# Kernel tuning notes

Measured on AMD Instinct MI355X. Metric: run time of the kernel, lower is better.

Reference implementation:

```python
import jax, jax.numpy as jnp
from jax import lax
import numpy as np

D_MODEL = 1024
BATCH = 8
SEQ = 8192
DEPTH = 2

GRID_W = 64
CTX_LEN = 256
N_BRANCH = 3
GLA_HEADS = 4
GLA_DK = 64
GLA_DV = 128
GLA_GATE_RANK = 16
GLA_GATE_NORM = 16.0
GLA_CHUNK = 64
MLA_HEADS = 8
MLA_Q_LORA = 256
MLA_KV_LORA = 128
MLA_NOPE = 64
MLA_ROPE = 32
MLA_DV = 64
ROPE_THETA = 10000.0
ROPE_FREQS = MLA_ROPE // 4
Q_BLOCK = 128
SC_W = 512
D_FF = 2816
NORM_EPS = 1e-6
IN_SIZES = (GLA_HEADS * GLA_DK, GLA_HEADS * GLA_DK, GLA_HEADS * GLA_DV, GLA_HEADS * GLA_DV,
            2 * GLA_GATE_RANK, MLA_Q_LORA, MLA_KV_LORA, MLA_ROPE, SC_W, SC_W, SC_W,
            N_BRANCH * D_MODEL)
IN_W = sum(IN_SIZES)


def rms_norm(x, g):
    xf = x.astype(jnp.float32)
    y = xf * lax.rsqrt(jnp.mean(xf * xf, axis=-1, keepdims=True) + NORM_EPS)
    return (y * g).astype(x.dtype)


def modulate(h, shift, scale):
    return h * (1.0 + scale) + shift


def flip(t):
    return jnp.flip(t, axis=1)


def split_proj(p):
    idx = np.cumsum(IN_SIZES)[:-1].tolist()
    return jnp.split(p, idx, axis=-1)


def dwconv3(u, w):
    L = u.shape[1]
    up = jnp.pad(u, ((0, 0), (1, 1), (0, 0)))
    return up[:, 0:L] * w[0] + up[:, 1:L + 1] * w[1] + up[:, 2:L + 2] * w[2]


def axial_rope(rows):
    row = jnp.repeat(jnp.arange(rows, dtype=jnp.float32), GRID_W)
    col = jnp.tile(jnp.arange(GRID_W, dtype=jnp.float32), rows)
    inv = ROPE_THETA ** (-jnp.arange(ROPE_FREQS, dtype=jnp.float32) / ROPE_FREQS)
    ang = jnp.stack([row[:, None] * inv, col[:, None] * inv], axis=1)
    return jnp.cos(ang), jnp.sin(ang)


def apply_rope(x, cos, sin):
    xr = x.reshape(x.shape[:-1] + (2, 2, ROPE_FREQS)).astype(jnp.float32)
    x0, x1 = xr[..., 0, :], xr[..., 1, :]
    out = jnp.stack([x0 * cos - x1 * sin, x1 * cos + x0 * sin], axis=-2)
    return out.reshape(x.shape).astype(x.dtype)


def gla_heads(t, dh):
    return t.reshape(t.shape[0], t.shape[1], GLA_HEADS, dh)


def gla_log_decay(lr, w2, b2):
    z = (lr @ w2 + b2).astype(jnp.float32)
    return gla_heads(jax.nn.log_sigmoid(z) / GLA_GATE_NORM, GLA_DK)


def gla_chunked(q, k, v, log_a, s0):
    B, L, H, DK = q.shape
    DV = v.shape[-1]
    nc = L // GLA_CHUNK
    to_chunks = lambda t: t.reshape(B, nc, GLA_CHUNK, H, t.shape[-1])
    qc, kc, vc = to_chunks(q), to_chunks(k), to_chunks(v)
    b = jnp.cumsum(to_chunks(log_a).astype(jnp.float32), axis=2)
    b_last = b[:, :, -1:]
    q_in = qc * jnp.exp(b)
    k_in = kc * jnp.exp(-b)
    k_st = kc * jnp.exp(b_last - b)
    lower = jnp.tril(jnp.ones((GLA_CHUNK, GLA_CHUNK), dtype=bool))
    a_intra = jnp.where(lower, jnp.einsum('bnihd,bnjhd->bnhij', q_in, k_in), 0.0)
    o_intra = jnp.einsum('bnhij,bnjhv->bnihv', a_intra, vc)
    u = jnp.einsum('bnjhd,bnjhv->bnhdv', k_st, vc)
    decay = jnp.exp(b_last[:, :, 0])

    def step(s, xs):
        q_n, d_n, u_n = xs
        o_n = jnp.einsum('bihd,bhdv->bihv', q_n, s)
        return d_n[..., None] * s + u_n, o_n

    s_fin, o_inter = lax.scan(step, s0.astype(jnp.float32),
                              (q_in.swapaxes(0, 1), decay.swapaxes(0, 1), u.swapaxes(0, 1)))
    o = o_intra + o_inter.swapaxes(0, 1)
    return o.reshape(B, L, H, DV).astype(v.dtype), s_fin


def gla_final_state(k, v, log_a):
    b = jnp.cumsum(log_a.astype(jnp.float32), axis=1)
    return jnp.einsum('blhd,blhv->bhdv', k * jnp.exp(b[:, -1:] - b), v)


def gla_branch(q_a, k_a, v_a, r_a, alr, lp, s_f0, s_b0):
    B, L = q_a.shape[:2]
    q = gla_heads(q_a, GLA_DK) * GLA_DK ** -0.5
    k = gla_heads(k_a, GLA_DK)
    v = gla_heads(v_a, GLA_DV)
    lr_f, lr_b = jnp.split(alr, 2, axis=-1)
    la_f = gla_log_decay(lr_f, lp['w_gk2'][0], lp['b_gk2'][0])
    la_b = gla_log_decay(lr_b, lp['w_gk2'][1], lp['b_gk2'][1])
    o_f, _ = gla_chunked(q, k, v, la_f, s_f0)
    o_b, _ = gla_chunked(flip(q), flip(k), flip(v), flip(la_b), s_b0)
    o = rms_norm(o_f + flip(o_b), lp['gla_norm_g'].reshape(GLA_HEADS, GLA_DV))
    return (o.reshape(B, L, GLA_HEADS * GLA_DV) * jax.nn.silu(r_a)) @ lp['w_br_a']


def mla_q(cq, lp, rope):
    B, L = cq.shape[:2]
    q = (rms_norm(cq, lp['mla_q_norm_g']) @ lp['w_uq']).reshape(B, L, MLA_HEADS, MLA_NOPE + MLA_ROPE)
    if rope is not None:
        q_rope = apply_rope(q[..., MLA_NOPE:], rope[0][:, None], rope[1][:, None])
        q = jnp.concatenate([q[..., :MLA_NOPE], q_rope], axis=-1)
    return q * (MLA_NOPE + MLA_ROPE) ** -0.5


def mla_kv(ckv, kr, lp, rope):
    B, L = ckv.shape[:2]
    kv = (rms_norm(ckv, lp['mla_kv_norm_g']) @ lp['w_ukv']).reshape(B, L, MLA_HEADS, MLA_NOPE + MLA_DV)
    k_nope, v = kv[..., :MLA_NOPE], kv[..., MLA_NOPE:]
    if rope is not None:
        kr = apply_rope(kr, rope[0], rope[1])
    k_rope = jnp.broadcast_to(kr[:, :, None, :], (B, L, MLA_HEADS, MLA_ROPE))
    return jnp.concatenate([k_nope, k_rope], axis=-1), v


def softmax_attend(q, k, v):
    s = jnp.einsum('bqhd,bkhd->bhqk', q, k).astype(jnp.float32)
    p = jax.nn.softmax(s, axis=-1).astype(v.dtype)
    return jnp.einsum('bhqk,bkhv->bqhv', p, v)


def blocked_attend(q, k, v):
    B, L, H, Dq = q.shape
    qb = q.reshape(B, L // Q_BLOCK, Q_BLOCK, H, Dq).swapaxes(0, 1)
    o = lax.map(lambda qq: softmax_attend(qq, k, v), qb)
    return o.swapaxes(0, 1).reshape(B, L, H, v.shape[-1])


def short_conv_branch(sb, sc, sx, lp):
    return (sb * dwconv3(sc * sx, lp['sc_w'])) @ lp['w_br_c']


def merge_branches(y_a, y_b, y_c, gates, lp):
    g_a, g_b, g_c = jnp.split(jax.nn.sigmoid(gates), N_BRANCH, axis=-1)
    return (g_a * y_a + g_b * y_b + g_c * y_c) @ lp['w_o']


def context_memory(proj_c, lp):
    _, k_a, v_a, _, alr, _, ckv, kr, _, _, _, _ = split_proj(proj_c)
    k = gla_heads(k_a, GLA_DK)
    v = gla_heads(v_a, GLA_DV)
    lr_f, lr_b = jnp.split(alr, 2, axis=-1)
    s_f = gla_final_state(k, v, gla_log_decay(lr_f, lp['w_gk2'][0], lp['b_gk2'][0]))
    s_b = gla_final_state(flip(k), flip(v), flip(gla_log_decay(lr_b, lp['w_gk2'][1], lp['b_gk2'][1])))
    k_m, v_m = mla_kv(ckv, kr, lp, None)
    return (k_m, v_m, s_f, s_b)


def latent_mixers(proj, lp, rope, mem):
    k_ctx, v_ctx, s_f, s_b = mem
    q_a, k_a, v_a, r_a, alr, cq, ckv, kr, sb, sc, sx, gates = split_proj(proj)
    y_a = gla_branch(q_a, k_a, v_a, r_a, alr, lp, s_f, s_b)
    q = mla_q(cq, lp, rope)
    k, v = mla_kv(ckv, kr, lp, rope)
    o = blocked_attend(q, jnp.concatenate([k, k_ctx], axis=1), jnp.concatenate([v, v_ctx], axis=1))
    y_b = o.reshape(o.shape[0], o.shape[1], MLA_HEADS * MLA_DV) @ lp['w_br_b']
    y_c = short_conv_branch(sb, sc, sx, lp)
    return merge_branches(y_a, y_b, y_c, gates, lp)


def context_mixers(proj_c, lp, mem):
    k_ctx, v_ctx, _, _ = mem
    q_a, k_a, v_a, r_a, alr, cq, _, _, sb, sc, sx, gates = split_proj(proj_c)
    zero = jnp.zeros((proj_c.shape[0], GLA_HEADS, GLA_DK, GLA_DV), jnp.float32)
    y_a = gla_branch(q_a, k_a, v_a, r_a, alr, lp, zero, zero)
    o = softmax_attend(mla_q(cq, lp, None), k_ctx, v_ctx)
    y_b = o.reshape(o.shape[0], o.shape[1], MLA_HEADS * MLA_DV) @ lp['w_br_b']
    y_c = short_conv_branch(sb, sc, sx, lp)
    return merge_branches(y_a, y_b, y_c, gates, lp)


def conv_ffn(h, lp):
    g = dwconv3(h @ lp['w_ffn_gate'], lp['ffn_conv_w']) + lp['ffn_conv_b']
    return (jax.nn.silu(g) * (h @ lp['w_ffn_up'])) @ lp['w_ffn_down']


def setup_inputs(seed: int = 0) -> dict:
    key = jax.random.key(seed)
    ks = iter(jax.random.split(key, 32))

    def nrm(shape, scale):
        return jax.random.normal(next(ks), shape, jnp.float32) * scale

    def gain(shape):
        return 1.0 + nrm(shape, 0.05)

    L = DEPTH
    D = D_MODEL
    return {
        'x': nrm((BATCH, SEQ, D), 1.0),
        'c': nrm((BATCH, D), 1.0),
        'ctx': nrm((BATCH, CTX_LEN, D), 1.0),
        'c_ctx': nrm((D,), 1.0),
        'w_ada': nrm((L, D, 6 * D), 0.5 * D ** -0.5),
        'b_ada': nrm((L, 6 * D), 0.02),
        'norm1_g': gain((L, D)),
        'w_in': nrm((L, D, IN_W), D ** -0.5),
        'w_gk2': nrm((L, 2, GLA_GATE_RANK, GLA_HEADS * GLA_DK), GLA_GATE_RANK ** -0.5),
        'b_gk2': nrm((L, 2, GLA_HEADS * GLA_DK), 0.1),
        'gla_norm_g': gain((L, GLA_HEADS * GLA_DV)),
        'mla_q_norm_g': gain((L, MLA_Q_LORA)),
        'w_uq': nrm((L, MLA_Q_LORA, MLA_HEADS * (MLA_NOPE + MLA_ROPE)), MLA_Q_LORA ** -0.5),
        'mla_kv_norm_g': gain((L, MLA_KV_LORA)),
        'w_ukv': nrm((L, MLA_KV_LORA, MLA_HEADS * (MLA_NOPE + MLA_DV)), MLA_KV_LORA ** -0.5),
        'sc_w': nrm((L, 3, SC_W), 3 ** -0.5),
        'w_br_a': nrm((L, GLA_HEADS * GLA_DV, D), (GLA_HEADS * GLA_DV) ** -0.5),
        'w_br_b': nrm((L, MLA_HEADS * MLA_DV, D), (MLA_HEADS * MLA_DV) ** -0.5),
        'w_br_c': nrm((L, SC_W, D), SC_W ** -0.5),
        'w_o': nrm((L, D, D), D ** -0.5),
        'norm2_g': gain((L, D)),
        'w_ffn_gate': nrm((L, D, D_FF), D ** -0.5),
        'w_ffn_up': nrm((L, D, D_FF), D ** -0.5),
        'ffn_conv_w': nrm((L, 3, D_FF), 3 ** -0.5),
        'ffn_conv_b': nrm((L, D_FF), 0.02),
        'w_ffn_down': nrm((L, D_FF, D), D_FF ** -0.5),
        'final_norm_g': gain((D,)),
    }


def reference(x, c, ctx, c_ctx, w_ada, b_ada, norm1_g, w_in, w_gk2, b_gk2, gla_norm_g,
              mla_q_norm_g, w_uq, mla_kv_norm_g, w_ukv, sc_w, w_br_a, w_br_b, w_br_c, w_o,
              norm2_g, w_ffn_gate, w_ffn_up, ffn_conv_w, ffn_conv_b, w_ffn_down, final_norm_g):
    rows = x.shape[1] // GRID_W
    rope = axial_rope(rows)
    xc = ctx
    for l in range(DEPTH):
        last = l == DEPTH - 1
        lp = {
            'w_gk2': w_gk2[l], 'b_gk2': b_gk2[l], 'gla_norm_g': gla_norm_g[l],
            'mla_q_norm_g': mla_q_norm_g[l], 'w_uq': w_uq[l],
            'mla_kv_norm_g': mla_kv_norm_g[l], 'w_ukv': w_ukv[l], 'sc_w': sc_w[l],
            'w_br_a': w_br_a[l], 'w_br_b': w_br_b[l], 'w_br_c': w_br_c[l], 'w_o': w_o[l],
            'w_ffn_gate': w_ffn_gate[l], 'w_ffn_up': w_ffn_up[l], 'ffn_conv_w': ffn_conv_w[l],
            'ffn_conv_b': ffn_conv_b[l], 'w_ffn_down': w_ffn_down[l],
        }
        mod = jax.nn.silu(c) @ w_ada[l] + b_ada[l]
        mod_c = jax.nn.silu(c_ctx) @ w_ada[l] + b_ada[l]
        sh1, sc1, g1, sh2, sc2, g2 = jnp.split(mod[:, None, :], 6, axis=-1)
# ... rest of the reference not shown
```

## Files before the change

kernel.hip:

```cpp
#include <hip/hip_runtime.h>
#include <hip/hip_cooperative_groups.h>
#include <cstdio>
#include <cstdint>
namespace cg = cooperative_groups;

typedef unsigned short u16;
typedef __attribute__((ext_vector_type(8))) short bf16x8;
typedef __attribute__((ext_vector_type(4))) float f32x4;
typedef __attribute__((ext_vector_type(16))) float f32x16;

#ifndef SINGLE_LAUNCH
#define SINGLE_LAUNCH 1
#endif

constexpr int DM = 1024, SEQ = 8192, CTXL = 256, NBATCH = 8, INW = 6592, INWP = 6656, DFF = 2816;
constexpr int C_QA = 0, C_KA = 256, C_VA = 512, C_RA = 1024, C_ALR = 1536, C_CQ = 1568, C_CKV = 1824,
              C_KR = 1952, C_SB = 1984, C_SC = 2496, C_SX = 3008, C_GATE = 3520;
constexpr int NKEY = SEQ + CTXL;
constexpr int NCHUNK = NKEY / 64;
constexpr float EPS = 1e-6f;
constexpr int LDS_BYTES = 65536 + 256;
constexpr int SLOT_OFF = 65536;
constexpr int NPH_PER = 11;
constexpr int NBG = 4;
// ... 284 lines not shown
    }
    *(uint4*)(dst + (size_t)(n0 + n) * K + k0 + k8) = o;
  }
}

__device__ void sincos_d(double a, double& s, double& c) {
  const double k = rint(a * 0.6366197723675814);
  double r = fma(-k, 1.5707963267948966, a);
  r = fma(-k, 6.123233995736766e-17, r);
  const int q = ((int)k) & 3;
  const double r2 = r * r;
  const double sp = r * (1.0 + r2 * (-1.0 / 6 + r2 * (1.0 / 120 + r2 * (-1.0 / 5040 + r2 * (1.0 / 362880 + r2 * (-1.0 / 39916800 + r2 * (1.0 / 6227020800.0)))))));
  const double cp = 1.0 + r2 * (-0.5 + r2 * (1.0 / 24 + r2 * (-1.0 / 720 + r2 * (1.0 / 40320 + r2 * (-1.0 / 3628800 + r2 * (1.0 / 479001600.0 + r2 * (-1.0 / 87178291200.0)))))));
  s = (q == 0) ? sp : (q == 1) ? cp : (q == 2) ? -sp : -cp;
  c = (q == 0) ? cp : (q == 1) ? -sp : (q == 2) ? -cp : sp;
}

constexpr int CV_WIN = 0, CV_UQ = 1664, CV_UKV = 1712, CV_BRA = 1744, CV_BRB = 1872, CV_BRC = 2000,
              CV_WO = 2128, CV_GATE = 2384, CV_UP = 3088, CV_DN = 3792, CV_LAYER = 4496;
constexpr int P0_CONV = 2 * CV_LAYER, P0_ADA = 2 * 192, P0_TOTAL = P0_CONV + P0_ADA + 1;

__device__ void phase0(const Params& p, int* ctr) {
  run_q8(ctr, QA_CNT(P0_TOTAL), [&](int q_, int j_) {
    const int it = QA_ID(q_, j_);
    const int tid = TIDX;
    if (it < P0_CONV) {
      const int l = it / CV_LAYER, j = it % CV_LAYER;
      u16* wl = p.wt + (size_t)l * W_LAYER;
      if (j < CV_UQ)       { const int jj = j - CV_WIN;  conv_tile(p.in[7] + (size_t)l * 1024 * INW, 1024, INW, wl + W_IN, nullptr, jj / 104, jj % 104); }
      else if (j < CV_UKV) { const int jj = j - CV_UQ;   conv_tile(p.in[12] + (size_t)l * 256 * 768, 256, 768, wl + W_UQ, p.in[11] + l * 256, jj / 12, jj % 12); }
      else if (j < CV_BRA) { const int jj = j - CV_UKV;  conv_tile(p.in[14] + (size_t)l * 128 * 1024, 128, 1024, wl + W_UKV, p.in[13] + l * 128, jj / 16, jj % 16); }
      else if (j < CV_BRB) { const int jj = j - CV_BRA;  conv_tile(p.in[16] + (size_t)l * 512 * 1024, 512, 1024, wl + W_BRA, nullptr, jj / 16, jj % 16); }
      else if (j < CV_BRC) { const int jj = j - CV_BRB;  conv_tile(p.in[17] + (size_t)l * 512 * 1024, 512, 1024, wl + W_BRB, nullptr, jj / 16, jj % 16); }
      else if (j < CV_WO)  { const int jj = j - CV_BRC;  conv_tile(p.in[18] + (size_t)l * 512 * 1024, 512, 1024, wl + W_BRC, nullptr, jj / 16, jj % 16); }
      else if (j < CV_GATE){ const int jj = j - CV_WO;   conv_tile(p.in[19] + (size_t)l * 1024 * 1024, 1024, 1024, wl + W_O, nullptr, jj / 16, jj % 16); }
      else if (j < CV_UP)  { const int jj = j - CV_GATE; conv_tile(p.in[21] + (size_t)l * 1024 * DFF, 1024, DFF, wl + W_GU, nullptr, jj / 44, jj % 44); }
      else if (j < CV_DN)  { const int jj = j - CV_UP;   conv_tile(p.in[22] + (size_t)l * 1024 * DFF, 1024, DFF, wl + W_GU + (size_t)DFF * 1024, nullptr, jj / 44, jj % 44); }
      else                 { const int jj = j - CV_DN;   conv_tile(p.in[25] + (size_t)l * DFF * 1024, DFF, 1024, wl + W_DN, nullptr, jj / 16, jj % 16); }
    } else if (it < P0_CONV + P0_ADA) {
      const int a = it - P0_CONV, l = a / 192, cg_ = a % 192;
      float* sc = (float*)smem;
      float* red = sc + 9 * 1024;
      for (int e = tid; e < 9 * 1024; e += 256) {
        const int v = e >> 10, k = e & 1023;
        const float cv = (v < 8) ? p.in[1][v * 1024 + k] : p.in[3][k];
        sc[e] = cv / (1.f + expf(-cv));
      }
      __syncthreads();
      const int kg = tid >> 5, cn = tid & 31;
      const float* wa = p.in[4] + (size_t)l * 1024 * 6144 + cg_ * 32 + cn;
      float a0 = 0, a1 = 0, a2 = 0, a3 = 0, a4 = 0, a5 = 0, a6 = 0, a7 = 0, a8 = 0;
#pragma unroll 8
      for (int i = 0; i < 128; ++i) {
        const int k = kg + 8 * i;
        const float w = wa[(size_t)k * 6144];
        a0 += sc[k] * w; a1 += sc[1024 + k] * w; a2 += sc[2048 + k] * w; a3 += sc[3072 + k] * w;
        a4 += sc[4096 + k] * w; a5 += sc[5120 + k] * w; a6 += sc[6144 + k] * w; a7 += sc[7168 + k] * w;
        a8 += sc[8192 + k] * w;
      }
      float* rr = red + kg * 288 + cn;
      rr[0] = a0; rr[32] = a1; rr[64] = a2; rr[96] = a3; rr[128] = a4; rr[160] = a5; rr[192] = a6; rr[224] = a7; rr[256] = a8;
      __syncthreads();
      for (int e = tid; e < 288; e += 256) {
        float s = 0.f;
#pragma unroll
        for (int g8 = 0; g8 < 8; ++g8) s += red[g8 * 288 + e];
        const int v = e >> 5, n = cg_ * 32 + (e & 31);
        p.mod[((size_t)l * 9 + v) * 6144 + n] = s + p.in[5][l * 6144 + n];
      }
    } else {
      for (int e = tid; e < 1024; e += 256) {
        const int pos = e >> 3, f = e & 7;
        const float inv = (f == 0) ? 1.0f : (f == 1) ? 0.31622776601683794f : (f == 2) ? 0.1f : (f == 3) ? 0.031622776601683794f
                        : (f == 4) ? 0.01f : (f == 5) ? 0.0031622776601683794f : (f == 6) ? 0.001f : 0.00031622776601683794f;
        const float ang = (float)pos * inv;
        double s, c; sincos_d((double)ang, s, c);
        p.rope[e * 2] = (float)c; p.rope[e * 2 + 1] = (float)s;
      }
    }
  });
}

__device__ void phase_norm(const Params& p, int l, int g, int which, int* ctr) {
  const int nitems = RG / 16;
  const float* gam = (which == 0 ? p.in[6] : p.in[20]) + l * DM;
  const int shoff = which == 0 ? 0 : 3072, scoff = which == 0 ? 1024 : 4096;
  const int from_input = (which == 0 && l == 0);
  for (int it = blockIdx.x; it < nitems; it += gridDim.x) {
    const int lane = TIDX & 63, wid = TIDX >> 6;
    const int r0 = it * 16 + wid * 4;
    const float* xr = xsrc_row_ptr(p, g, r0, from_input);
    const float* mrow = p.mod + ((size_t)l * 9 + mod_index(p, g, r0)) * 6144;
    float4 v[4][4], gg[4], sh[4], sc[4];
#pragma unroll
    for (int rr = 0; rr < 4; ++rr)
#pragma unroll
      for (int i = 0; i < 4; ++i) v[rr][i] = *(const float4*)(xr + (size_t)rr * DM + lane * 4 + i * 256);
#pragma unroll
    for (int i = 0; i < 4; ++i) {
      const int c = lane * 4 + i * 256;
      gg[i] = *(const float4*)(gam + c); sh[i] = *(const float4*)(mrow + shoff + c); sc[i] = *(const float4*)(mrow + scoff + c);
    }
#pragma unroll
    for (int rr = 0; rr < 4; ++rr) {
      float ss = 0.f;
#pragma unroll
      for (int i = 0; i < 4; ++i)
        ss += v[rr][i].x * v[rr][i].x + v[rr][i].y * v[rr][i].y + v[rr][i].z * v[rr][i].z + v[rr][i].w * v[rr][i].w;
      ss = wave_sum(ss);
      const float rstd = rsqrtf(ss * (1.f / 1024.f) + EPS);
#pragma unroll
      for (int i = 0; i < 4; ++i) {
        const int c = lane * 4 + i * 256;
        uint2 o;
        o.x = pack2(v[rr][i].x * rstd * gg[i].x * (1.f + sc[i].x) + sh[i].x, v[rr][i].y * rstd * gg[i].y * (1.f + sc[i].y) + sh[i].y);
        o.y = pack2(v[rr][i].z * rstd * gg[i].z * (1.f + sc[i].z) + sh[i].z, v[rr][i].w * rstd * gg[i].w * (1.f + sc[i].w) + sh[i].w);
        *(uint2*)(p.h + (size_t)(r0 + rr) * DM + c) = o;
      }
    }
  }
}

__device__ void phase_proj(const Params& p, int l, int* ctr) {
  const int MT = RG / 128, NT = INWP / 128;
  const u16* W = p.wt + (size_t)l * W_LAYER + W_IN;
  run_q8(ctr, GEMM_CNT(MT, NT), [&](int q_, int j_) {
    int mt, nt; tile_order(j_, mlo(q_ + 1, MT) - mlo(q_, MT), NT, mt, nt); mt += mlo(q_, MT);
    f32x4 acc[4][4];
    gemm_core<4>(p.h + (size_t)mt * 128 * DM, DM, W + (size_t)nt * 128 * DM, DM, DM, acc);
    EPI_VARS
    uint2 o[4][4];
#pragma unroll
    for (int wi = 0; wi < 4; ++wi)
#pragma unroll
      for (int xi = 0; xi < 4; ++xi) {
        o[wi][xi].x = pack2(acc[wi][xi][0], acc[wi][xi][1]); o[wi][xi].y = pack2(acc[wi][xi][2], acc[wi][xi][3]);
      }
    if (nt * 128 + wc_ * 64 < INW)
      store_tile_bf16<4>(o, p.proj + (size_t)(mt * 128 + wr_ * 64) * INW + nt * 128 + wc_ * 64, INW);
  });
}

__device__ void postproj_rows(const Params& p, int l, int it) {
  const int lane = TIDX & 63, wid = TIDX >> 6;
  const float* scw = p.in[15] + (size_t)l * 3 * 512;
  for (int rr = 0; rr < 4; ++rr) {
    const int r = it * 16 + wid * 4 + rr;
    int bl, pos, isctx; rowinfo(r, NBG, bl, pos, isctx);
    const u16* pr = p.proj + (size_t)r * INW;
    const int Lr = isctx ? CTXL : SEQ;
    const int c0 = lane * 8;
    const uint2 u_cq = *(const uint2*)(pr + C_CQ + lane * 4);
    const unsigned u_ckv = *(const unsigned*)(pr + C_CKV + lane * 2);
    const u16 u_kr = pr[C_KR + (lane & 31)];
    const uint4 sb = *(const uint4*)(pr + C_SB + c0);
    const uint4 sc1 = *(const uint4*)(pr + C_SC + c0);
    const uint4 sx1 = *(const uint4*)(pr + C_SX + c0);
    uint4 sc0 = make_uint4(0, 0, 0, 0), sx0 = sc0, sc2 = sc0, sx2 = sc0;
    if (pos > 0) { sc0 = *(const uint4*)(pr - INW + C_SC + c0); sx0 = *(const uint4*)(pr - INW + C_SX + c0); }
    if (pos < Lr - 1) { sc2 = *(const uint4*)(pr + INW + C_SC + c0); sx2 = *(const uint4*)(pr + INW + C_SX + c0); }
    {
      const uint2 u = u_cq;
      const float a = bflo(u.x), b = bfhi(u.x), c = bflo(u.y), d = bfhi(u.y);
      float ss = wave_sum(a * a + b * b + c * c + d * d);
      if (lane == 0) p.rstdq[r] = rsqrtf(ss * (1.f / 256.f) + EPS);
    }
    {
// ... 273 lines not shown
  run_q8(ctr, QA_CNT(n_scan + n_q + n_kv), [&](int q_, int j_) {
    const int it = QA_ID(q_, j_);
    if (it < n_scan) gla_scan(p, it);
    else if (it < n_scan + n_q) q_tile(p, l, it - n_scan);
    else kv_tile(p, l, it - n_scan - n_q);
  });
}

__device__ __forceinline__ bf16x8 pack8(const f32x16& a, int o) {
  union { bf16x8 v; unsigned u[4]; } r;
  r.u[0] = pack2(a[o + 0], a[o + 1]); r.u[1] = pack2(a[o + 2], a[o + 3]);
  r.u[2] = pack2(a[o + 4], a[o + 5]); r.u[3] = pack2(a[o + 6], a[o + 7]);
  return r.v;
}
__device__ __forceinline__ bf16x8 ld2x8(const u16* p0) {
  union { bf16x8 v; uint2 u[2]; } r;
  r.u[0] = *(const uint2*)p0; r.u[1] = *(const uint2*)(p0 + 8);
  return r.v;
}

__device__ void attn_item(const Params& p, int it) {
  const int tid = TIDX, lane = tid & 63, wid = tid >> 6, l31 = lane & 31, hh = lane >> 5;
  const int qb = it % 66, bh = it / 66, h = bh & 7, bl = bh >> 3;
  const int r0 = qb < 64 ? bl * SEQ + qb * 128 : NBG * SEQ + bl * CTXL + (qb - 64) * 128;
  const int kt0 = qb < 64 ? 0 : 128;
  const int nkt = NCHUNK - kt0;
  constexpr int KROW = 208, VROW = 144, BUFB = 64 * KROW + 64 * VROW;
  bf16x8 qf[6];
  {
    const u16* qp = p.q + (size_t)(r0 + 32 * wid + l31) * 768 + h * 96 + 8 * hh;
#pragma unroll
    for (int s = 0; s < 6; ++s) qf[s] = *(const bf16x8*)(qp + 16 * s);
  }
  const u16* kbase = p.kf + (size_t)bh * NKEY * 96;
  const u16* vbase = p.vt + (size_t)bh * 64 * NKEY;
  uint4 kr0, kr1, kr2, vr0, vr1;
  const int kdst0 = (tid / 12) * KROW + (tid % 12) * 16;
  const int kdst1 = ((tid + 256) / 12) * KROW + ((tid + 256) % 12) * 16;
  const int kdst2 = ((tid + 512) / 12) * KROW + ((tid + 512) % 12) * 16;
  const int vdst0 = 64 * KROW + (tid >> 3) * VROW + (tid & 7) * 16;
  const int vdst1 = vdst0 + 32 * VROW;
  const int vsrc0 = (tid >> 3) * NKEY + (tid & 7) * 8;
  const int vsrc1 = vsrc0 + 32 * NKEY;
  {
    const u16* kp = kbase + (size_t)kt0 * 64 * 96 + tid * 8;
    kr0 = *(const uint4*)(kp); kr1 = *(const uint4*)(kp + 2048); kr2 = *(const uint4*)(kp + 4096);
    vr0 = *(const uint4*)(vbase + vsrc0 + kt0 * 64); vr1 = *(const uint4*)(vbase + vsrc1 + kt0 * 64);
    *(uint4*)(smem + kdst0) = kr0; *(uint4*)(smem + kdst1) = kr1; *(uint4*)(smem + kdst2) = kr2;
    *(uint4*)(smem + vdst0) = vr0; *(uint4*)(smem + vdst1) = vr1;
  }
  __builtin_amdgcn_s_waitcnt(0x0F70);
  __syncthreads();
  f32x16 oacc[2];
#pragma unroll
  for (int e = 0; e < 16; ++e) { oacc[0][e] = 0.f; oacc[1][e] = 0.f; }
  float m_run = -1e30f, l_run = 0.f;
  for (int t = 0; t < nkt; ++t) {
    const int cur = t & 1;
    {
      const int tn = kt0 + min(t + 1, nkt - 1);
      const u16* kp = kbase + (size_t)tn * 64 * 96 + tid * 8;
      kr0 = *(const uint4*)(kp); kr1 = *(const uint4*)(kp + 2048); kr2 = *(const uint4*)(kp + 4096);
      vr0 = *(const uint4*)(vbase + vsrc0 + tn * 64); vr1 = *(const uint4*)(vbase + vsrc1 + tn * 64);
    }
    __builtin_amdgcn_sched_barrier(0);
    const char* Kl = smem + cur * BUFB;
    const char* Vl = Kl + 64 * KROW;
    f32x16 sacc[2];
#pragma unroll
    for (int kb = 0; kb < 2; ++kb) {
#pragma unroll
      for (int e = 0; e < 16; ++e) sacc[kb][e] = 0.f;
#pragma unroll
      for (int s = 0; s < 6; ++s) {
        const bf16x8 a = *(const bf16x8*)(Kl + (32 * kb + l31) * KROW + 32 * s + 16 * hh);
        sacc[kb] = __builtin_amdgcn_mfma_f32_32x32x16_bf16(a, qf[s], sacc[kb], 0, 0, 0);
      }
    }
    float mx = sacc[0][0];
#pragma unroll
    for (int e = 1; e < 16; ++e) mx = fmaxf(mx, sacc[0][e]);
#pragma unroll
    for (int e = 0; e < 16; ++e) mx = fmaxf(mx, sacc[1][e]);
    mx = fmaxf(mx, __shfl_xor(mx, 32));
    const float m_new = fmaxf(m_run, mx);
    const float alpha = __builtin_amdgcn_exp2f(m_run - m_new);
    m_run = m_new;
    float ps = 0.f;
#pragma unroll
    for (int kb = 0; kb < 2; ++kb)
#pragma unroll
      for (int e = 0; e < 16; ++e) { const float pv = __builtin_amdgcn_exp2f(sacc[kb][e] - m_new); sacc[kb][e] = pv; ps += pv; }
    l_run = l_run * alpha + ps;
#pragma unroll
    for (int e = 0; e < 16; ++e) { oacc[0][e] *= alpha; oacc[1][e] *= alpha; }
#pragma unroll
    for (int kb = 0; kb < 2; ++kb)
#pragma unroll
      for (int s2 = 0; s2 < 2; ++s2) {
        const bf16x8 pfr = pack8(sacc[kb], 8 * s2);
#pragma unroll
        for (int dt = 0; dt < 2; ++dt) {
          const bf16x8 a = ld2x8((const u16*)(Vl + (32 * dt + l31) * VROW) + 32 * kb + 16 * s2 + 4 * hh);
          oacc[dt] = __builtin_amdgcn_mfma_f32_32x32x16_bf16(a, pfr, oacc[dt], 0, 0, 0);
        }
      }
    __builtin_amdgcn_sched_barrier(0);
    {
      char* nb = smem + (cur ^ 1) * BUFB;
      *(uint4*)(nb + kdst0) = kr0; *(uint4*)(nb + kdst1) = kr1; *(uint4*)(nb + kdst2) = kr2;
      *(uint4*)(nb + vdst0) = vr0; *(uint4*)(nb + vdst1) = vr1;
    }
    __syncthreads();
  }
  l_run += __shfl_xor(l_run, 32);
  const float inv = 1.f / l_run;
  u16* op = p.h + (size_t)RG * 512 + (size_t)(r0 + 32 * wid + l31) * 512 + h * 64;
#pragma unroll
  for (int dt = 0; dt < 2; ++dt)
#pragma unroll
    for (int gq_ = 0; gq_ < 4; ++gq_) {
      const int dv0 = 32 * dt + 8 * gq_ + 4 * hh;
      uint2 o;
      o.x = pack2(oacc[dt][4 * gq_ + 0] * inv, oacc[dt][4 * gq_ + 1] * inv);
      o.y = pack2(oacc[dt][4 * gq_ + 2] * inv, oacc[dt][4 * gq_ + 3] * inv);
      *(uint2*)(op + dv0) = o;
    }
}

__device__ void gla_out(const Params& p, int l, int it) {
  const int tid = TIDX, lane = tid & 63, wid = tid >> 6, l31 = lane & 31, hh = lane >> 5;
  const int bl = it / (NCHUNK * 4), rem = it % (NCHUNK * 4), cidx = rem >> 2, h = rem & 3;
  const int r0 = chunk_row(bl, cidx, NBG);
  u16* tiles = (u16*)smem;
  u16* vT = (u16*)(smem + 36864);
  float* part = (float*)(smem + 55296);
  {
    const int t = tid >> 2, c16 = (tid & 3) * 16;
#pragma unroll
    for (int a = 0; a < 4; ++a) {
      const u16* src = p.gq + (size_t)a * RG * 256 + (size_t)(r0 + t) * 256 + h * 64 + c16;
      const uint4 u0 = *(const uint4*)src, u1 = *(const uint4*)(src + 8);
      u16* d = tiles + a * 4608 + t * 72 + c16;
      *(uint4*)d = u0; *(uint4*)(d + 8) = u1;
    }
    const int dvc = (tid & 3) * 32;
    const u16* vp = p.proj + (size_t)(r0 + t) * INW + C_VA + h * 128 + dvc;
#pragma unroll
    for (int i = 0; i < 4; ++i) {
      const uint4 vv = *(const uint4*)(vp + i * 8);
      u16* dst = vT + (size_t)(dvc + i * 8) * 72 + t;
      dst[0] = (u16)(vv.x & 0xffff); dst[72] = (u16)(vv.x >> 16);
      dst[144] = (u16)(vv.y & 0xffff); dst[216] = (u16)(vv.y >> 16);
      dst[288] = (u16)(vv.z & 0xffff); dst[360] = (u16)(vv.z >> 16);
      dst[432] = (u16)(vv.w & 0xffff); dst[504] = (u16)(vv.w >> 16);
    }
  }
  const int itl = wid & 1, dvh = wid >> 1;
  const size_t cb = ((size_t)(bl * NCHUNK + cidx) * 4 + h) * 2;
  bf16x8 sfr[2][2][4];
#pragma unroll
  for (int dir = 0; dir < 2; ++dir)
#pragma unroll
    for (int dt = 0; dt < 2; ++dt)
#pragma unroll
      for (int s4 = 0; s4 < 4; ++s4)
        sfr[dir][dt][s4] = *(const bf16x8*)(p.ss + (cb + dir) * 8192 + (64 * dvh + 32 * dt + l31) * 64 + 16 * s4 + 8 * hh);
  __syncthreads();
  f32x16 oacc[2];
#pragma unroll
  for (int e = 0; e < 16; ++e) { oacc[0][e] = 0.f; oacc[1][e] = 0.f; }
#pragma unroll
  for (int dir = 0; dir < 2; ++dir) {
    const u16* Qt = tiles + (dir * 2) * 4608;
    const u16* Kt = tiles + (dir * 2 + 1) * 4608;
    bf16x8 qfr[4];
#pragma unroll
    for (int s = 0; s < 4; ++s) qfr[s] = *(const bf16x8*)(Qt + (32 * itl + l31) * 72 + 16 * s + 8 * hh);
    f32x16 aacc[2];
#pragma unroll
    for (int jt = 0; jt < 2; ++jt) {
#pragma unroll
      for (int e = 0; e < 16; ++e) aacc[jt][e] = 0.f;
#pragma unroll
      for (int s = 0; s < 4; ++s) {
        const bf16x8 a = *(const bf16x8*)(Kt + (32 * jt + l31) * 72 + 16 * s + 8 * hh);
        aacc[jt] = __builtin_amdgcn_mfma_f32_32x32x16_bf16(a, qfr[s], aacc[jt], 0, 0, 0);
      }
      const int i_tok = 32 * itl + l31;
#pragma unroll
      for (int e = 0; e < 16; ++e) {
        const int j_tok = 32 * jt + (e & 3) + 8 * (e >> 2) + 4 * hh;
        const bool keep = dir ? (j_tok >= i_tok) : (j_tok <= i_tok);
        if (!keep) aacc[jt][e] = 0.f;
      }
    }
#pragma unroll
    for (int dt = 0; dt < 2; ++dt) {
      const int dvrow = 64 * dvh + 32 * dt + l31;
#pragma unroll
      for (int jt = 0; jt < 2; ++jt)
#pragma unroll
        for (int s2 = 0; s2 < 2; ++s2) {
          const bf16x8 pfr = pack8(aacc[jt], 8 * s2);
          const bf16x8 a = ld2x8(vT + dvrow * 72 + 32 * jt + 16 * s2 + 4 * hh);
          oacc[dt] = __builtin_amdgcn_mfma_f32_32x32x16_bf16(a, pfr, oacc[dt], 0, 0, 0);
        }
#pragma unroll
      for (int s = 0; s < 4; ++s) {
        oacc[dt] = __builtin_amdgcn_mfma_f32_32x32x16_bf16(sfr[dir][dt][s], qfr[s], oacc[dt], 0, 0, 0);
      }
    }
  }
  float ss = 0.f;
#pragma unroll
  for (int e = 0; e < 16; ++e) ss += oacc[0][e] * oacc[0][e] + oacc[1][e] * oacc[1][e];
  ss += __shfl_xor(ss, 32);
  if (hh == 0) part[wid * 32 + l31] = ss;
  __syncthreads();
  const float totss = part[wid * 32 + l31] + part[(wid ^ 2) * 32 + l31];
  const float rstd = rsqrtf(totss * (1.f / 128.f) + EPS);
  const int r = r0 + 32 * itl + l31;
  const float* gam = p.in[10] + l * 512 + h * 128;
  u16* aa = p.h;
#pragma unroll
  for (int dt = 0; dt < 2; ++dt)
#pragma unroll
    for (int gq_ = 0; gq_ < 4; ++gq_) {
      const int dv0 = 64 * dvh + 32 * dt + 8 * gq_ + 4 * hh;
      const uint2 ra = *(const uint2*)(p.proj + (size_t)r * INW + C_RA + h * 128 + dv0);
      const float4 g4 = *(const float4*)(gam + dv0);
      uint2 o;
      o.x = pack2(oacc[dt][4 * gq_ + 0] * rstd * g4.x * silu_f(bflo(ra.x)), oacc[dt][4 * gq_ + 1] * rstd * g4.y * silu_f(bfhi(ra.x)));
      o.y = pack2(oacc[dt][4 * gq_ + 2] * rstd * g4.z * silu_f(bflo(ra.y)), oacc[dt][4 * gq_ + 3] * rstd * g4.w * silu_f(bfhi(ra.y)));
      *(uint2*)(aa + (size_t)r * 512 + h * 128 + dv0) = o;
    }
}

__device__ void phase_attn(const Params& p, int l, int* ctr) {
  const int n_attn = NBG * 8 * 66, n_gla = NBG * NCHUNK * 4;
  const int per_q = n_attn >> 3;
  run_q8(ctr, [=](int q_) { return per_q + ((n_gla - q_ + 7) >> 3); }, [&](int q_, int j_) {
    if (j_ < per_q) attn_item(p, ((j_ / 66) * 8 + q_) * 66 + (j_ % 66));
    else gla_out(p, l, QA_ID(q_, j_ - per_q));
  });
}

__device__ void phase_merge(const Params& p, int l, int* ctr) {
  const int MT = RG / 128, NT = 16;
  const u16* wl = p.wt + (size_t)l * W_LAYER;
  run_q8(ctr, GEMM_CNT(MT, NT), [&](int q_, int j_) {
    int mt, nt; tile_order(j_, mlo(q_ + 1, MT) - mlo(q_, MT), NT, mt, nt); mt += mlo(q_, MT);
    f32x4 macc[2][4];
#pragma unroll
    for (int a = 0; a < 2; ++a)
#pragma unroll
      for (int b = 0; b < 4; ++b) macc[a][b] = f32x4{0.f, 0.f, 0.f, 0.f};
    EPI_VARS
#pragma unroll 1
    for (int br = 0; br < 3; ++br) {
      const u16* X = (br == 0) ? p.h : (br == 1) ? p.h + (size_t)RG * 512 : p.uc;
      const u16* W = wl + (br == 0 ? W_BRA : br == 1 ? W_BRB : W_BRC);
      f32x4 acc[2][4];
      uint2 gts[2][4];
#pragma unroll
      for (int wi = 0; wi < 2; ++wi)
#pragma unroll
        for (int xi = 0; xi < 4; ++xi) {
          const int r = mt * 128 + EPI_TR(xi), n = nt * 64 + wc_ * 32 + wi * 16 + fq_ * 4;
          gts[wi][xi] = *(const uint2*)(p.proj + (size_t)r * INW + C_GATE + br * 1024 + n);
        }
      gemm_core<2>(X + (size_t)mt * 128 * 512, 512, W + (size_t)nt * 64 * 512, 512, 512, acc);
#pragma unroll
      for (int wi = 0; wi < 2; ++wi)
#pragma unroll
        for (int xi = 0; xi < 4; ++xi) {
          const uint2 gt = gts[wi][xi];
          macc[wi][xi][0] += sigmoid_f(bflo(gt.x)) * acc[wi][xi][0];
          macc[wi][xi][1] += sigmoid_f(bfhi(gt.x)) * acc[wi][xi][1];
          macc[wi][xi][2] += sigmoid_f(bflo(gt.y)) * acc[wi][xi][2];
          macc[wi][xi][3] += sigmoid_f(bfhi(gt.y)) * acc[wi][xi][3];
        }
    }
    uint2 o[2][4];
#pragma unroll
    for (int wi = 0; wi < 2; ++wi)
#pragma unroll
      for (int xi = 0; xi < 4; ++xi) {
        o[wi][xi].x = pack2(macc[wi][xi][0], macc[wi][xi][1]); o[wi][xi].y = pack2(macc[wi][xi][2], macc[wi][xi][3]);
      }
    store_tile_bf16<2>(o, p.m + (size_t)(mt * 128 + wr_ * 64) * DM + nt * 64 + wc_ * 32, DM);
  });
}

__device__ void phase_resid(const Params& p, int l, int g, int which, int* ctr) {
  const int MT = RG / 128, NT = 8;
  const u16* wl = p.wt + (size_t)l * W_LAYER;
  const u16* X = which == 0 ? p.m : p.proj + (size_t)RG * DFF;
  const int ldx = which == 0 ? DM : DFF, K = which == 0 ? DM : DFF;
  const u16* W = wl + (which == 0 ? W_O : W_DN);
  const int goff = which == 0 ? 2048 : 5120;
  const int from_input = (which == 0 && l == 0);
  run_q8(ctr, GEMM_CNT(MT, NT), [&](int q_, int j_) {
    int mt, nt; tile_order(j_, mlo(q_ + 1, MT) - mlo(q_, MT), NT, mt, nt); mt += mlo(q_, MT);
    f32x4 acc[4][4];
    gemm_core<4>(X + (size_t)mt * 128 * ldx, ldx, W + (size_t)nt * 128 * K, K, K, acc);
    EPI_VARS
    const float* mrow = p.mod + ((size_t)l * 9 + mod_index(p, g, mt * 128)) * 6144 + goff;
    float4 gv[4];
#pragma unroll
    for (int wi = 0; wi < 4; ++wi) gv[wi] = *(const float4*)(mrow + nt * 128 + EPI_NN(wi));
#pragma unroll
    for (int xi = 0; xi < 4; ++xi) {
      const int r = mt * 128 + EPI_TR(xi);
      const float* xs = xsrc_row_ptr(p, g, r, from_input);
      float* xd = xrow_ptr(p, g, r);
      float4 xv[4];
#pragma unroll
      for (int wi = 0; wi < 4; ++wi) xv[wi] = *(const float4*)(xs + nt * 128 + EPI_NN(wi));
#pragma unroll
      for (int wi = 0; wi < 4; ++wi) {
        float4 o;
        o.x = xv[wi].x + gv[wi].x * acc[wi][xi][0]; o.y = xv[wi].y + gv[wi].y * acc[wi][xi][1];
        o.z = xv[wi].z + gv[wi].z * acc[wi][xi][2]; o.w = xv[wi].w + gv[wi].w * acc[wi][xi][3];
        *(float4*)(xd + nt * 128 + EPI_NN(wi)) = o;
      }
    }
  });
}

__device__ void phase_gu(const Params& p, int l, int* ctr) {
  const int MT = RG / 128, NT = 44;
  const u16* W = p.wt + (size_t)l * W_LAYER + W_GU;
  run_q8(ctr, GEMM_CNT(MT, NT), [&](int q_, int j_) {
    int mt, nt; tile_order(j_, mlo(q_ + 1, MT) - mlo(q_, MT), NT, mt, nt); mt += mlo(q_, MT);
    f32x4 acc[4][4];
    gemm_core<4>(p.h + (size_t)mt * 128 * DM, DM, W + (size_t)nt * 128 * DM, DM, DM, acc);
    EPI_VARS
    u16* dst = p.proj + (nt >= 22 ? (size_t)RG * DFF : 0);
    const int nb = (nt >= 22 ? nt - 22 : nt) * 128;
    uint2 o[4][4];
#pragma unroll
    for (int wi = 0; wi < 4; ++wi)
#pragma unroll
      for (int xi = 0; xi < 4; ++xi) {
        o[wi][xi].x = pack2(acc[wi][xi][0], acc[wi][xi][1]); o[wi][xi].y = pack2(acc[wi][xi][2], acc[wi][xi][3]);
      }
    store_tile_bf16<4>(o, dst + (size_t)(mt * 128 + wr_ * 64) * DFF + nb + wc_ * 64, DFF);
  });
}

struct ActIn { uint4 g0, g1, g2, uu; float4 w0a, w0b, w1a, w1b, w2a, w2b, ba, bb; };
__device__ __forceinline__ void act_load(ActIn& a, const u16* G, const u16* UP, const float* cw, const float* cb, int r, int c0) {
  int bl, pos, isctx; rowinfo(r, NBG, bl, pos, isctx);
  const int L = isctx ? CTXL : SEQ;
  const u16* gp = G + (size_t)r * DFF + c0;
  a.g1 = *(const uint4*)gp;
  a.g0 = make_uint4(0, 0, 0, 0); a.g2 = a.g0;
  if (pos > 0) a.g0 = *(const uint4*)(gp - DFF);
  if (pos < L - 1) a.g2 = *(const uint4*)(gp + DFF);
  a.uu = *(const uint4*)(UP + (size_t)r * DFF + c0);
  a.w0a = *(const float4*)(cw + c0); a.w0b = *(const float4*)(cw + c0 + 4);
  a.w1a = *(const float4*)(cw + DFF + c0); a.w1b = *(const float4*)(cw + DFF + c0 + 4);
  a.w2a = *(const float4*)(cw + 2 * DFF + c0); a.w2b = *(const float4*)(cw + 2 * DFF + c0 + 4);
  a.ba = *(const float4*)(cb + c0); a.bb = *(const float4*)(cb + c0 + 4);
}
__device__ __forceinline__ uint4 act_compute(const ActIn& a) {
  uint4 o;
#define ACT2(G0, G1, G2, UU, W0L, W0H, W1L, W1H, W2L, W2H, BL, BH) \
  pack2(silu_f(W0L * bflo(G0) + W1L * bflo(G1) + W2L * bflo(G2) + BL) * bflo(UU), \
        silu_f(W0H * bfhi(G0) + W1H * bfhi(G1) + W2H * bfhi(G2) + BH) * bfhi(UU))
  o.x = ACT2(a.g0.x, a.g1.x, a.g2.x, a.uu.x, a.w0a.x, a.w0a.y, a.w1a.x, a.w1a.y, a.w2a.x, a.w2a.y, a.ba.x, a.ba.y);
  o.y = ACT2(a.g0.y, a.g1.y, a.g2.y, a.uu.y, a.w0a.z, a.w0a.w, a.w1a.z, a.w1a.w, a.w2a.z, a.w2a.w, a.ba.z, a.ba.w);
  o.z = ACT2(a.g0.z, a.g1.z, a.g2.z, a.uu.z, a.w0b.x, a.w0b.y, a.w1b.x, a.w1b.y, a.w2b.x, a.w2b.y, a.bb.x, a.bb.y);
  o.w = ACT2(a.g0.w, a.g1.w, a.g2.w, a.uu.w, a.w0b.z, a.w0b.w, a.w1b.z, a.w1b.w, a.w2b.z, a.w2b.w, a.bb.z, a.bb.w);
#undef ACT2
  return o;
}

__device__ void phase_act(const Params& p, int l, int* ctr) {
  const int nitems = RG / 8;
  const float* cw = p.in[23] + (size_t)l * 3 * DFF;
  const float* cb = p.in[24] + (size_t)l * DFF;
  const u16* G = p.proj;
  u16* UP = p.proj + (size_t)RG * DFF;
  for (int it = blockIdx.x; it < nitems; it += gridDim.x) {
    const int tid = TIDX;
    for (int k = 0; k < 12; k += 2) {
      const int e0 = tid + k * 256, e1 = e0 + 256;
      const bool two = (k + 1 < 11);
      const int r0 = it * 8 + e0 / 352, c00 = (e0 % 352) * 8;
      const int r1 = it * 8 + (two ? e1 / 352 : 0), c01 = two ? (e1 % 352) * 8 : 0;
      ActIn a0, a1;
      act_load(a0, G, UP, cw, cb, r0, c00);
      act_load(a1, G, UP, cw, cb, r1, c01);
      const uint4 o0 = act_compute(a0), o1 = act_compute(a1);
      *(uint4*)(UP + (size_t)r0 * DFF + c00) = o0;
      if (two) *(uint4*)(UP + (size_t)r1 * DFF + c01) = o1;
    }
  }
}

__device__ void phase_final(const Params& p, int* ctr) {
  const int nitems = NBATCH * SEQ / 16;
  const float* gam = p.in[26];
  for (int it = blockIdx.x; it < nitems; it += gridDim.x) {
    const int lane = TIDX & 63, wid = TIDX >> 6;
    float* xr = p.out + ((size_t)it * 16 + wid * 4) * DM;
    float4 v[4][4], gg[4];
#pragma unroll
    for (int rr = 0; rr < 4; ++rr)
#pragma unroll
      for (int i = 0; i < 4; ++i) v[rr][i] = *(const float4*)(xr + (size_t)rr * DM + lane * 4 + i * 256);
#pragma unroll
    for (int i = 0; i < 4; ++i) gg[i] = *(const float4*)(gam + lane * 4 + i * 256);
#pragma unroll
    for (int rr = 0; rr < 4; ++rr) {
      float ss = 0.f;
#pragma unroll
      for (int i = 0; i < 4; ++i)
        ss += v[rr][i].x * v[rr][i].x + v[rr][i].y * v[rr][i].y + v[rr][i].z * v[rr][i].z + v[rr][i].w * v[rr][i].w;
      ss = wave_sum(ss);
      const float rstd = rsqrtf(ss * (1.f / 1024.f) + EPS);
#pragma unroll
      for (int i = 0; i < 4; ++i) {
        float4 o; o.x = v[rr][i].x * rstd * gg[i].x; o.y = v[rr][i].y * rstd * gg[i].y; o.z = v[rr][i].z * rstd * gg[i].z; o.w = v[rr][i].w * rstd * gg[i].w;
        *(float4*)(xr + (size_t)rr * DM + lane * 4 + i * 256) = o;
      }
    }
  }
}

#define XB_TMO      128
#define XB_XCNT(j)  (256  + 64 * (j))
#define XB_XSUB(j)  (1280 + 64 * (j))
#define XB_XGEN(j)  (2304 + 64 * (j))
#define XB_TOP      3328
#define XB_TOPGEN   3392
#define XCD_BAR_WORDS 3456
#define XB_SPIN_CAP (1u << 22)
#define LAS __attribute__((address_space(3)))
__device__ __forceinline__ unsigned xb_ld(unsigned* p)              { return __hip_atomic_load(p, __ATOMIC_RELAXED, __HIP_MEMORY_SCOPE_AGENT); }
__device__ __forceinline__ unsigned xb_add(unsigned* p, unsigned v) { return __hip_atomic_fetch_add(p, v, __ATOMIC_RELAXED, __HIP_MEMORY_SCOPE_AGENT); }
__device__ __forceinline__ unsigned xb_xcc_id() { return (unsigned)__builtin_amdgcn_s_getreg((3 << 11) | 20) & 0xFu; }
#define XB_SPIN(cond, bar) do { unsigned _sp = 0; while (cond) { __builtin_amdgcn_s_sleep(1); \
    if ((++_sp & 255u) == 0u) { if (xb_ld(&(bar)[XB_TMO])) break; if (_sp > XB_SPIN_CAP) { atomicAdd(&(bar)[XB_TMO], 1u); break; } } } } while (0)
struct XcdBarrier { unsigned* bar; unsigned x; volatile LAS unsigned* st; };
__device__ __forceinline__ XcdBarrier xcd_barrier_post(unsigned* bar, volatile LAS unsigned* st) {
  XcdBarrier b; b.bar = bar; b.x = xb_xcc_id(); b.st = st;
  if (threadIdx.x == 0) (void)xb_add(&bar[XB_XCNT(b.x)], 1u);
  return b;
}
__device__ __forceinline__ void xcd_barrier_complete(unsigned* bar, unsigned x, unsigned& nloc, unsigned& nx) {
  const unsigned G = gridDim.x * gridDim.y * gridDim.z;
  unsigned sum, cnt, mine, sp = 0u;
  for (;;) {
    sum = 0u; cnt = 0u; mine = 0u;
#pragma unroll
    for (unsigned j = 0; j < 16; ++j) { const unsigned c = xb_ld(&bar[XB_XCNT(j)]); sum += c; cnt += (c > 0u) ? 1u : 0u; mine = (j == x) ? c : mine; }
    if (sum == G) break;
    __builtin_amdgcn_s_sleep(1);
    if ((++sp & 255u) == 0u) { if (xb_ld(&bar[XB_TMO])) break; if (sp > XB_SPIN_CAP) { atomicAdd(&bar[XB_TMO], 1u); break; } }
  }
  nloc = mine > 0u ? mine : 1u; nx = cnt > 0u ? cnt : 1u;
// ... 116 lines not shown
```

Baseline: 14.35 ms.

## Skip last-layer context rows, lazy softmax rescale, pipelined fused merge GEMM

Result: faster. 13.84 ms (-3.6%).

```diff
diff --git a/kernel.hip b/kernel.hip
--- a/kernel.hip
+++ b/kernel.hip
@@ -390,7 +390,7 @@
 }
 
 __device__ void phase_norm(const Params& p, int l, int g, int which, int* ctr) {
-  const int nitems = RG / 16;
+  const int nitems = (which == 1 && l == 1) ? NBG * SEQ / 16 : RG / 16;
   const float* gam = (which == 0 ? p.in[6] : p.in[20]) + l * DM;
   const int shoff = which == 0 ? 0 : 3072, scoff = which == 0 ? 1024 : 4096;
   const int from_input = (which == 0 && l == 0);
@@ -830,18 +830,25 @@
     for (int e = 1; e < 16; ++e) mx = fmaxf(mx, sacc[0][e]);
 #pragma unroll
     for (int e = 0; e < 16; ++e) mx = fmaxf(mx, sacc[1][e]);
-    mx = fmaxf(mx, __shfl_xor(mx, 32));
-    const float m_new = fmaxf(m_run, mx);
-    const float alpha = __builtin_amdgcn_exp2f(m_run - m_new);
-    m_run = m_new;
+    {
+      const unsigned mu = __float_as_uint(mx);
+      const auto sw = __builtin_amdgcn_permlane32_swap(mu, mu, false, false);
+      mx = fmaxf(__uint_as_float(sw[0]), __uint_as_float(sw[1]));
+    }
+    if (!__all(mx - m_run <= 8.f)) {
+      const float m_new = fmaxf(m_run, mx);
+      const float alpha = __builtin_amdgcn_exp2f(m_run - m_new);
+      m_run = m_new;
+      l_run *= alpha;
+#pragma unroll
+      for (int e = 0; e < 16; ++e) { oacc[0][e] *= alpha; oacc[1][e] *= alpha; }
+    }
     float ps = 0.f;
 #pragma unroll
     for (int kb = 0; kb < 2; ++kb)
 #pragma unroll
-      for (int e = 0; e < 16; ++e) { const float pv = __builtin_amdgcn_exp2f(sacc[kb][e] - m_new); sacc[kb][e] = pv; ps += pv; }
-    l_run = l_run * alpha + ps;
-#pragma unroll
-    for (int e = 0; e < 16; ++e) { oacc[0][e] *= alpha; oacc[1][e] *= alpha; }
+      for (int e = 0; e < 16; ++e) { const float pv = __builtin_amdgcn_exp2f(sacc[kb][e] - m_run); sacc[kb][e] = pv; ps += pv; }
+    l_run += ps;
 #pragma unroll
     for (int kb = 0; kb < 2; ++kb)
 #pragma unroll
@@ -986,49 +993,105 @@
 }
 
 __device__ void phase_attn(const Params& p, int l, int* ctr) {
-  const int n_attn = NBG * 8 * 66, n_gla = NBG * NCHUNK * 4;
-  const int per_q = n_attn >> 3;
+  const int nqb = (l == 1) ? 64 : 66, nck = (l == 1) ? 128 : NCHUNK;
+  const int per_q = NBG * nqb;
+  const int n_gla = NBG * nck * 4;
   run_q8(ctr, [=](int q_) { return per_q + ((n_gla - q_ + 7) >> 3); }, [&](int q_, int j_) {
-    if (j_ < per_q) attn_item(p, ((j_ / 66) * 8 + q_) * 66 + (j_ % 66));
-    else gla_out(p, l, QA_ID(q_, j_ - per_q));
+    if (j_ < per_q) attn_item(p, ((j_ / nqb) * 8 + q_) * 66 + (j_ % nqb));
+    else {
+      const int gi = QA_ID(q_, j_ - per_q);
+      gla_out(p, l, (gi / (nck * 4)) * (NCHUNK * 4) + gi % (nck * 4));
+    }
   });
 }
 
 __device__ void phase_merge(const Params& p, int l, int* ctr) {
-  const int MT = RG / 128, NT = 16;
+  const int MT = (l == 1 ? NBG * SEQ / 128 : RG / 128), NT = 16;
   const u16* wl = p.wt + (size_t)l * W_LAYER;
   run_q8(ctr, GEMM_CNT(MT, NT), [&](int q_, int j_) {
     int mt, nt; tile_order(j_, mlo(q_ + 1, MT) - mlo(q_, MT), NT, mt, nt); mt += mlo(q_, MT);
-    f32x4 macc[2][4];
+    const int tid = TIDX, lane = tid & 63, wid = tid >> 6;
+    const int wr = wid >> 1, wc = wid & 1, fr = lane & 15, fq = lane >> 4;
+    f32x4 macc[2][4], acc[2][4];
 #pragma unroll
     for (int a = 0; a < 2; ++a)
 #pragma unroll
-      for (int b = 0; b < 4; ++b) macc[a][b] = f32x4{0.f, 0.f, 0.f, 0.f};
-    EPI_VARS
-#pragma unroll 1
-    for (int br = 0; br < 3; ++br) {
-      const u16* X = (br == 0) ? p.h : (br == 1) ? p.h + (size_t)RG * 512 : p.uc;
-      const u16* W = wl + (br == 0 ? W_BRA : br == 1 ? W_BRB : W_BRC);
-      f32x4 acc[2][4];
-      uint2 gts[2][4];
-#pragma unroll
-      for (int wi = 0; wi < 2; ++wi)
-#pragma unroll
-        for (int xi = 0; xi < 4; ++xi) {
-          const int r = mt * 128 + EPI_TR(xi), n = nt * 64 + wc_ * 32 + wi * 16 + fq_ * 4;
-          gts[wi][xi] = *(const uint2*)(p.proj + (size_t)r * INW + C_GATE + br * 1024 + n);
+      for (int b = 0; b < 4; ++b) { macc[a][b] = f32x4{0.f, 0.f, 0.f, 0.f}; acc[a][b] = f32x4{0.f, 0.f, 0.f, 0.f}; }
+    const int srow = tid >> 3, schunk = (tid & 7) ^ ((tid >> 4) & 7);
+    const size_t xo = (size_t)(mt * 128 + srow) * 512 + schunk * 8;
+    const size_t wo = (size_t)(nt * 64 + srow) * 512 + schunk * 8;
+    const u16* xg0 = p.h + xo;
+    const u16* xg1 = p.h + (size_t)RG * 512 + xo;
+    const u16* xg2 = p.uc + xo;
+    const u16* wg0 = wl + W_BRA + wo;
+    const u16* wg1 = wl + W_BRB + wo;
+    const u16* wg2 = wl + W_BRC + wo;
+    const int g = fr >> 1;
+    const int lo0 = fr * 128 + ((fq ^ g) << 4), lo1 = fr * 128 + (((fq ^ g) ^ 4) << 4);
+    const char* xb = smem + wr * 8192;
+    const char* wb = smem + 16384 + wc * 4096;
+    char* sdst = smem + tid * 16;
+    const u16* gbase = p.proj + (size_t)(mt * 128 + wr * 64 + fr) * INW + C_GATE + nt * 64 + wc * 32 + fq * 4;
+    uint2 gts[2][4];
+#pragma unroll
+    for (int wi = 0; wi < 2; ++wi)
+#pragma unroll
+      for (int xi = 0; xi < 4; ++xi) gts[wi][xi] = *(const uint2*)(gbase + (size_t)xi * 16 * INW + wi * 16);
+    __syncthreads();
+#pragma unroll
+    for (int i = 0; i < 4; ++i) {
+      glds16(xg0 + i * (32 * 512), sdst + i * 4096);
+      if (i < 2) glds16(wg0 + i * (32 * 512), sdst + 16384 + i * 4096);
+    }
+    for (int kt = 0; kt < 24; ++kt) {
+      asm volatile("s_waitcnt vmcnt(0)" ::: "memory");
+      __syncthreads();
+      const int cb = (kt & 1) * 32768;
+      if (kt + 1 < 24) {
+        const int nbr = (kt + 1) >> 3, ko = ((kt + 1) & 7) * 64, nb = 32768 - cb;
+        const u16* xg = (nbr == 0 ? xg0 : nbr == 1 ? xg1 : xg2) + ko;
+        const u16* wg = (nbr == 0 ? wg0 : nbr == 1 ? wg1 : wg2) + ko;
+#pragma unroll
+        for (int i = 0; i < 4; ++i) {
+          glds16(xg + i * (32 * 512), sdst + nb + i * 4096);
+          if (i < 2) glds16(wg + i * (32 * 512), sdst + nb + 16384 + i * 4096);
         }
-      gemm_core<2>(X + (size_t)mt * 128 * 512, 512, W + (size_t)nt * 64 * 512, 512, 512, acc);
-#pragma unroll
-      for (int wi = 0; wi < 2; ++wi)
-#pragma unroll
-        for (int xi = 0; xi < 4; ++xi) {
-          const uint2 gt = gts[wi][xi];
-          macc[wi][xi][0] += sigmoid_f(bflo(gt.x)) * acc[wi][xi][0];
-          macc[wi][xi][1] += sigmoid_f(bfhi(gt.x)) * acc[wi][xi][1];
-          macc[wi][xi][2] += sigmoid_f(bflo(gt.y)) * acc[wi][xi][2];
-          macc[wi][xi][3] += sigmoid_f(bfhi(gt.y)) * acc[wi][xi][3];
-        }
+      }
+      bf16x8 wf[2][2], xf[2][4];
+#pragma unroll
+      for (int i = 0; i < 2; ++i) {
+        wf[0][i] = *(const bf16x8*)(wb + cb + i * 2048 + lo0);
+        wf[1][i] = *(const bf16x8*)(wb + cb + i * 2048 + lo1);
+      }
+#pragma unroll
+      for (int i = 0; i < 4; ++i) {
+        xf[0][i] = *(const bf16x8*)(xb + cb + i * 2048 + lo0);
+        xf[1][i] = *(const bf16x8*)(xb + cb + i * 2048 + lo1);
+      }
+      __builtin_amdgcn_sched_barrier(0);
+#pragma unroll
+      for (int k = 0; k < 2; ++k)
+#pragma unroll
+        for (int wi = 0; wi < 2; ++wi)
+#pragma unroll
+          for (int xi = 0; xi < 4; ++xi)
+            acc[wi][xi] = __builtin_amdgcn_mfma_f32_16x16x32_bf16(wf[k][wi], xf[k][xi], acc[wi][xi], 0, 0, 0);
+      __builtin_amdgcn_sched_barrier(0);
+      if ((kt & 7) == 7) {
+        const int br = kt >> 3;
+#pragma unroll
+        for (int wi = 0; wi < 2; ++wi)
+#pragma unroll
+          for (int xi = 0; xi < 4; ++xi) {
+            const uint2 gt = gts[wi][xi];
+            macc[wi][xi][0] += sigmoid_f(bflo(gt.x)) * acc[wi][xi][0];
+            macc[wi][xi][1] += sigmoid_f(bfhi(gt.x)) * acc[wi][xi][1];
+            macc[wi][xi][2] += sigmoid_f(bflo(gt.y)) * acc[wi][xi][2];
+            macc[wi][xi][3] += sigmoid_f(bfhi(gt.y)) * acc[wi][xi][3];
+            acc[wi][xi] = f32x4{0.f, 0.f, 0.f, 0.f};
+            if (br < 2) gts[wi][xi] = *(const uint2*)(gbase + (size_t)xi * 16 * INW + wi * 16 + (br + 1) * 1024);
+          }
+      }
     }
     uint2 o[2][4];
 #pragma unroll
@@ -1037,12 +1100,12 @@
       for (int xi = 0; xi < 4; ++xi) {
         o[wi][xi].x = pack2(macc[wi][xi][0], macc[wi][xi][1]); o[wi][xi].y = pack2(macc[wi][xi][2], macc[wi][xi][3]);
       }
-    store_tile_bf16<2>(o, p.m + (size_t)(mt * 128 + wr_ * 64) * DM + nt * 64 + wc_ * 32, DM);
+    store_tile_bf16<2>(o, p.m + (size_t)(mt * 128 + wr * 64) * DM + nt * 64 + wc * 32, DM);
   });
 }
 
 __device__ void phase_resid(const Params& p, int l, int g, int which, int* ctr) {
-  const int MT = RG / 128, NT = 8;
+  const int MT = (l == 1 ? NBG * SEQ / 128 : RG / 128), NT = 8;
   const u16* wl = p.wt + (size_t)l * W_LAYER;
   const u16* X = which == 0 ? p.m : p.proj + (size_t)RG * DFF;
   const int ldx = which == 0 ? DM : DFF, K = which == 0 ? DM : DFF;
@@ -1078,7 +1141,7 @@
 }
 
 __device__ void phase_gu(const Params& p, int l, int* ctr) {
-  const int MT = RG / 128, NT = 44;
+  const int MT = (l == 1 ? NBG * SEQ / 128 : RG / 128), NT = 44;
   const u16* W = p.wt + (size_t)l * W_LAYER + W_GU;
   run_q8(ctr, GEMM_CNT(MT, NT), [&](int q_, int j_) {
     int mt, nt; tile_order(j_, mlo(q_ + 1, MT) - mlo(q_, MT), NT, mt, nt); mt += mlo(q_, MT);
@@ -1127,7 +1190,7 @@
 }
 
 __device__ void phase_act(const Params& p, int l, int* ctr) {
-  const int nitems = RG / 8;
+  const int nitems = (l == 1) ? NBG * SEQ / 8 : RG / 8;
   const float* cw = p.in[23] + (size_t)l * 3 * DFF;
   const float* cb = p.in[24] + (size_t)l * DFF;
   const u16* G = p.proj;
```
